# Kernel tuning notes

Hardware: AMD Instinct MI355X
Metric: run time of the kernel (lower is better)

Reference implementation:

```python
import jax, jax.numpy as jnp
from jax import lax

D_MODEL = 2048
BATCH = 4
SEQ = 2048
DEPTH = 2
DEC_BATCH = 128
DEC_SEQ = 4
PAST_LEN = 16384

HGRN_WIDTH = D_MODEL // 2
HGRN_HEAD_DIM = 128
HGRN_HEADS = HGRN_WIDTH // HGRN_HEAD_DIM
HGRN_CHUNK = 64
POOL_WIDTH = D_MODEL - HGRN_WIDTH
POOL_WINDOWS = (2, 4, 8, 16)
POOL_GROUPS = len(POOL_WINDOWS)
POOL_GROUP_DIM = POOL_WIDTH // POOL_GROUPS
POOL_BUF = max(POOL_WINDOWS) - 1
IN_PROJ_WIDTH = 4 * HGRN_WIDTH + POOL_WIDTH
PEER_HEADS = 8
PEER_N_KEYS = 128
PEER_N_EXPERTS = PEER_N_KEYS ** 2
PEER_TOPK = 16
PEER_QUERY_DIM = 256
PEER_HALF = PEER_QUERY_DIM // 2
PEER_BLOCK = 128
N_MOD = 6
EPS = 1e-6


def rmsnorm(x, g):
    xf = x.astype(jnp.float32)
    y = xf * lax.rsqrt(jnp.mean(xf * xf, axis=-1, keepdims=True) + EPS)
    return (y * g.astype(jnp.float32)).astype(x.dtype)


def modulate(x, shift, scale):
    return x * (1 + scale[:, None]) + shift[:, None]


def hgrn2_chunked(q, k, v, log_f, s0, chunk):
    dt = v.dtype
    B, T, H, DK = q.shape
    DV = v.shape[-1]
    n = -(-T // chunk)
    pad = n * chunk - T

    def prep(a):
        a = jnp.pad(a.astype(jnp.float32), ((0, 0), (0, pad), (0, 0), (0, 0)))
        return a.reshape(B, n, chunk, H, a.shape[-1]).swapaxes(0, 1)

    mask = jnp.tril(jnp.ones((chunk, chunk), dtype=bool))[None, :, :, None, None]

    def step(S, inp):
        qc, kc, vc, gc = inp
        G = jnp.cumsum(gc, axis=1)
        o_inter = jnp.einsum('bthk,bhkv->bthv', qc * jnp.exp(G), S)
        diff = G[:, :, None] - G[:, None, :]
        decay = jnp.exp(jnp.where(mask, diff, -jnp.inf))
        A = jnp.einsum('bthk,bshk,btshk->bths', qc, kc, decay)
        o_intra = jnp.einsum('bths,bshv->bthv', A, vc)
        g_end = G[:, -1]
        k_dec = kc * jnp.exp(g_end[:, None] - G)
        S_new = jnp.exp(g_end)[..., None] * S + jnp.einsum('bshk,bshv->bhkv', k_dec, vc)
        return S_new, o_inter + o_intra

    S_fin, o = lax.scan(step, s0.astype(jnp.float32), (prep(q), prep(k), prep(v), prep(log_f)))
    o = o.swapaxes(0, 1).reshape(B, n * chunk, H, DV)[:, :T]
    return o.astype(dt), S_fin.astype(s0.dtype)


def multiscale_pool(v, buf, start_pos):
    B, T, W = v.shape
    full = jnp.concatenate([buf.astype(v.dtype), v], axis=1)
    cs = jnp.pad(jnp.cumsum(full.astype(jnp.float32), axis=1), ((0, 0), (1, 0), (0, 0)))
    pos = start_pos + jnp.arange(T, dtype=jnp.int32)
    vf = v.astype(jnp.float32)
    outs = []
    for gi, w in enumerate(POOL_WINDOWS):
        sl = slice(gi * POOL_GROUP_DIM, (gi + 1) * POOL_GROUP_DIM)
        hi = cs[:, POOL_BUF + 1:POOL_BUF + 1 + T, sl]
        lo = cs[:, POOL_BUF + 1 - w:POOL_BUF + 1 - w + T, sl]
        cnt = jnp.minimum(w, pos + 1).astype(jnp.float32)
        outs.append((hi - lo) / cnt[None, :, None] - vf[..., sl])
    pooled = jnp.stack(outs, axis=2)
    return pooled, full[:, -POOL_BUF:]


def peer_ffn(h, wq, keys, u_tab, v_tab):
    B, T, D = h.shape
    N = B * T
    xt = h.reshape(N, D)
    qry = (xt @ wq).reshape(N, PEER_HEADS, 2, PEER_HALF).astype(jnp.float32)
    qry = qry * lax.rsqrt(jnp.mean(qry * qry, axis=-1, keepdims=True) + EPS)
    scores = jnp.einsum('nhpd,hpkd->nhpk', qry, keys.astype(jnp.float32))
    s1, i1 = lax.top_k(scores[:, :, 0], PEER_TOPK)
    s2, i2 = lax.top_k(scores[:, :, 1], PEER_TOPK)
    cand = (s1[..., :, None] + s2[..., None, :]).reshape(N, PEER_HEADS, PEER_TOPK * PEER_TOPK)
    cidx = (i1[..., :, None] * PEER_N_KEYS + i2[..., None, :]).reshape(N, PEER_HEADS, PEER_TOPK * PEER_TOPK)
    top_s, top_pos = lax.top_k(cand, PEER_TOPK)
    eidx = jnp.take_along_axis(cidx, top_pos, axis=-1)
    gate = jax.nn.softmax(top_s, axis=-1).astype(h.dtype)
    nb = -(-N // PEER_BLOCK)
    pad = nb * PEER_BLOCK - N
    xb = jnp.pad(xt, ((0, pad), (0, 0))).reshape(nb, PEER_BLOCK, D)
    eb = jnp.pad(eidx, ((0, pad), (0, 0), (0, 0))).reshape(nb, PEER_BLOCK, PEER_HEADS, PEER_TOPK)
    gb = jnp.pad(gate, ((0, pad), (0, 0), (0, 0))).reshape(nb, PEER_BLOCK, PEER_HEADS, PEER_TOPK)

    def block(args):
        xs, es, gs = args
        u = u_tab[es]
        a = jax.nn.gelu(jnp.einsum('bd,bhkd->bhk', xs, u), approximate=False) * gs
        return jnp.einsum('bhk,bhkd->bd', a, v_tab[es])

    out = lax.map(block, (xb, eb, gb)).reshape(nb * PEER_BLOCK, D)[:N]
    return out.reshape(B, T, D)


def hybrid_layer(x, c, hgrn_state, pool_buf, start_pos, lb, w_ada, b_ada, norm1_g, norm2_g,
                 w_in, w_out, hgrn_norm_g, pool_w, pool_b, pool_scale,
                 peer_wq, peer_keys, peer_u, peer_v):
    B, T, D = x.shape
    mod = jax.nn.silu(c) @ w_ada + b_ada
    sh1, sc1, g1, sh2, sc2, g2 = jnp.split(mod, N_MOD, axis=-1)
    h = modulate(rmsnorm(x, norm1_g), sh1, sc1)
    z = h @ w_in
    zq, zf, zi, zg, zp = jnp.split(
        z, [HGRN_WIDTH, 2 * HGRN_WIDTH, 3 * HGRN_WIDTH, 4 * HGRN_WIDTH], axis=-1)

    def heads(a):
        return a.reshape(B, T, HGRN_HEADS, HGRN_HEAD_DIM)

    q = jax.nn.silu(heads(zq))
    zf32 = heads(zf).astype(jnp.float32)
    lbh = lb.reshape(HGRN_HEADS, HGRN_HEAD_DIM).astype(jnp.float32)
    log_f = jnp.logaddexp(jnp.log(lbh), jnp.log1p(-lbh) + jax.nn.log_sigmoid(zf32))
    k = (1 - lbh) * jax.nn.sigmoid(-zf32)
    o, new_state = hgrn2_chunked(q, k, heads(zi), log_f, hgrn_state, min(HGRN_CHUNK, T))
    o_a = (rmsnorm(o, hgrn_norm_g) * jax.nn.silu(heads(zg))).reshape(B, T, HGRN_WIDTH)

    pooled, new_buf = multiscale_pool(zp, pool_buf, start_pos)
    pooled = pooled.astype(x.dtype)
    o_b = (jnp.einsum('btgi,gio->btgo', pooled, pool_w)
           + pool_b.reshape(POOL_GROUPS, POOL_GROUP_DIM)) * pool_scale.reshape(POOL_GROUPS, POOL_GROUP_DIM)
    o_b = o_b.reshape(B, T, POOL_WIDTH)

    mix = jnp.concatenate([o_a, o_b], axis=-1) @ w_out
    x = x + g1[:, None] * mix

    h2 = modulate(rmsnorm(x, norm2_g), sh2, sc2)
    x = x + g2[:, None] * peer_ffn(h2, peer_wq, peer_keys, peer_u, peer_v)
    return x, new_state, new_buf


def setup_inputs(seed: int = 0) -> dict:
    key = jax.random.key(seed)
    ks = jax.random.split(key, 24)

    def nrm(k, shape, scale):
        return jax.random.normal(k, shape, jnp.float32) * scale

    D = D_MODEL
    return {
        "x_prompt": nrm(ks[0], (BATCH, SEQ, D), 1.0),
        "x_sample": nrm(ks[1], (DEC_BATCH, DEC_SEQ, D), 1.0),
        "c_prompt": nrm(ks[2], (BATCH, D), 1.0),
        "c_sample": nrm(ks[3], (DEC_BATCH, D), 1.0),
        "state_hgrn": nrm(ks[4], (DEPTH, DEC_BATCH, HGRN_HEADS, HGRN_HEAD_DIM, HGRN_HEAD_DIM), 0.2),
        "state_pool": nrm(ks[5], (DEPTH, DEC_BATCH, POOL_BUF, POOL_WIDTH), 1.0),
        "w_ada": nrm(ks[6], (DEPTH, D, N_MOD * D), 0.5 * D ** -0.5),
        "b_ada": nrm(ks[7], (DEPTH, N_MOD * D), 0.01),
        "norm1_g": 1.0 + nrm(ks[8], (DEPTH, D), 0.02),
        "norm2_g": 1.0 + nrm(ks[9], (DEPTH, D), 0.02),
        "w_in": nrm(ks[10], (DEPTH, D, IN_PROJ_WIDTH), D ** -0.5),
        "w_out": nrm(ks[11], (DEPTH, D, D), D ** -0.5),
        "lb_logits": nrm(ks[12], (DEPTH, HGRN_WIDTH), 1.0),
        "hgrn_norm_g": 1.0 + nrm(ks[13], (DEPTH, HGRN_HEAD_DIM), 0.02),
        "pool_w": nrm(ks[14], (DEPTH, POOL_GROUPS, POOL_GROUP_DIM, POOL_GROUP_DIM), POOL_GROUP_DIM ** -0.5),
        "pool_b": nrm(ks[15], (DEPTH, POOL_WIDTH), 0.01),
        "pool_scale": 1.0 + nrm(ks[16], (DEPTH, POOL_WIDTH), 0.02),
        "peer_wq": nrm(ks[17], (DEPTH, D, PEER_HEADS * PEER_QUERY_DIM), D ** -0.5),
        "peer_keys": nrm(ks[18], (DEPTH, PEER_HEADS, 2, PEER_N_KEYS, PEER_HALF), PEER_HALF ** -0.5),
        "peer_u": nrm(ks[19], (DEPTH, PEER_N_EXPERTS, D), D ** -0.5),
        "peer_v": nrm(ks[20], (DEPTH, PEER_N_EXPERTS, D), PEER_HEADS ** -0.5),
        "final_g": 1.0 + nrm(ks[21], (D,), 0.02),
        "w_ada_final": nrm(ks[22], (D, 2 * D), 0.5 * D ** -0.5),
        "b_ada_final": nrm(ks[23], (2 * D,), 0.01),
    }


def reference(x_prompt, x_sample, c_prompt, c_sample, state_hgrn, state_pool,
              w_ada, b_ada, norm1_g, norm2_g, w_in, w_out, lb_logits, hgrn_norm_g,
              pool_w, pool_b, pool_scale, peer_wq, peer_keys, peer_u, peer_v,
              final_g, w_ada_final, b_ada_final):
    lb_all = jnp.cumsum(jax.nn.softmax(lb_logits.astype(jnp.float32), axis=0), axis=0)
    lb_all = lb_all - lb_all[0:1]

    zero_state = jnp.zeros((BATCH, HGRN_HEADS, HGRN_HEAD_DIM, HGRN_HEAD_DIM), x_prompt.dtype)
    zero_buf = jnp.zeros((BATCH, POOL_BUF, POOL_WIDTH), x_prompt.dtype)

    xp, xs = x_prompt, x_sample
    sp_list, bp_list, ss_list, bs_list = [], [], [], []
    for l in range(DEPTH):
        w = (lb_all[l], w_ada[l], b_ada[l], norm1_g[l], norm2_g[l], w_in[l], w_out[l],
             hgrn_norm_g[l], pool_w[l], pool_b[l], pool_scale[l],
             peer_wq[l], peer_keys[l], peer_u[l], peer_v[l])
        xp, sp, bp = hybrid_layer(xp, c_prompt, zero_state, zero_buf, 0, *w)
        xs, ss, bs = hybrid_layer(xs, c_sample, state_hgrn[l], state_pool[l], PAST_LEN, *w)
        sp_list.append(sp)
        bp_list.append(bp)
        ss_list.append(ss)
        bs_list.append(bs)

    def final_norm(x, c):
        mod = jax.nn.silu(c) @ w_ada_final + b_ada_final
        sh, sc = jnp.split(mod, 2, axis=-1)
        return modulate(rmsnorm(x, final_g), sh, sc)

    y_prompt = final_norm(xp, c_prompt)
    y_sample = final_norm(xs, c_sample)
    return (y_prompt, y_sample, jnp.stack(sp_list), jnp.stack(bp_list), jnp.stack(ss_list), jnp.stack(bs_list))
```

## Files before the change

kernel.hip:

```cpp
#ifndef HIPEMU
#include <hip/hip_runtime.h>
#include <cstdio>
#endif
#include <stdint.h>

#ifndef CFG_PB
#define CFG_PB 4
#define CFG_SEQ 2048
#define CFG_DB 128
#endif

#ifdef HIPEMU
#define DEV inline
#define LAS
#define READLANE_I(v, l) emu_readlane((v), (l))
#define READLANE_F(v, l) emu_readlane_f((v), (l))
#define MFMA_BF16(a, b, c) emu_mfma_bf16_16x16x32((a), (b), (c))
#define MFMA_F32(a, b, c) emu_mfma_f32_16x16x4((a), (b), (c))
#define SDOT8(a, b, c) emu_sdot8((a), (b), (c))
#define __expf expf
#define __logf logf
#else
#define DEV __device__ __forceinline__
#define LAS __attribute__((address_space(3)))
// ... 407 lines not shown
        }
#pragma unroll
        for (int i = 0; i < 4; ++i)
#pragma unroll
            for (int j = 0; j < 4; ++j)
#pragma unroll
                for (int r = 0; r < 4; ++r) part[(w * 64 + 16 * i + 4 * g + r) * 68 + 16 * j + c16] = acc[i][j][r];
        __syncthreads();
        {
            const int row = tid >> 3, c8 = (tid & 7) * 8; f32x4 s0 = (f32x4){0.f, 0.f, 0.f, 0.f}, s1 = s0;
#pragma unroll
            for (int ww = 0; ww < 8; ++ww) { s0 += *(const f32x4*)(part + (ww * 64 + row) * 68 + c8); s1 += *(const f32x4*)(part + (ww * 64 + row) * 68 + c8 + 4); }
            if (r0 + row < NTOK) f(r0 + row, n0 + c8, s0, s1);
        }
        __syncthreads();
    }
}
struct SmallResid { const float* xlo; const float* xhi; const bf16_t* x16; const float* gmod; bf16_t* out;
    DEV void operator()(int row, int col, f32x4 v0, f32x4 v1) const { const float* gr = gmod + (size_t)tok_batch(row) * MODW + col; f32x4 x0, x1;
        if (x16) { const u32x4 xw = *(const u32x4*)(x16 + (size_t)row * D + col); x0 = (f32x4){lo16(xw.x), hi16(xw.x), lo16(xw.y), hi16(xw.y)}; x1 = (f32x4){lo16(xw.z), hi16(xw.z), lo16(xw.w), hi16(xw.w)}; }
        else { const float* xr = (row < NP ? xlo + (size_t)row * D : xhi + (size_t)(row - NP) * D) + col; x0 = *(const f32x4*)xr; x1 = *(const f32x4*)(xr + 4); }
        const f32x4 o0 = x0 + *(const f32x4*)gr * v0, o1 = x1 + *(const f32x4*)(gr + 4) * v1;
        u32x4 ow; ow.x = pack2(o0[0], o0[1]); ow.y = pack2(o0[2], o0[3]); ow.z = pack2(o1[0], o1[1]); ow.w = pack2(o1[2], o1[3]); *(u32x4*)(out + (size_t)row * D + col) = ow; } };
struct SmallF32 { float* out; DEV void operator()(int row, int col, f32x4 v0, f32x4 v1) const { float* o = out + (size_t)row * D + col; *(f32x4*)o = v0; *(f32x4*)(o + 4) = v1; } };

DEV void transpose_tile(const float* src, int ld_src, bf16_t* dst, int ld_dst, float* tile) {
    const int tid = threadIdx.x;
#pragma unroll
    for (int i = 0; i < 2; ++i) { const int idx = tid + i * 512, r = idx >> 4, c4 = idx & 15; const f32x4 v = *(const f32x4*)(src + (size_t)r * ld_src + c4 * 4);
        float* t = tile + r * 65 + c4 * 4; t[0] = v[0]; t[1] = v[1]; t[2] = v[2]; t[3] = v[3]; }
    __syncthreads();
    const int n = tid >> 3, kg = tid & 7; const float* t = tile + (kg * 8) * 65 + n;
    u32x4 w; w.x = pack2(t[0], t[65]); w.y = pack2(t[2 * 65], t[3 * 65]); w.z = pack2(t[4 * 65], t[5 * 65]); w.w = pack2(t[6 * 65], t[7 * 65]);
    *(u32x4*)(dst + (size_t)n * ld_dst + kg * 8) = w;
    __syncthreads();
}
constexpr int ADA_UNITS = MODW / 128, ADA_RT = (NC + 15) / 16, ADA_AS = 72;
DEV void ada_direct_unit(const Params& p, int unit, unsigned char* lds) {
    const int tid = threadIdx.x, lane = tid & 63, w = wave_id(), rho = lane & 15, gam = lane >> 4;
    const int n0 = unit * 128;
    const float* W; const float* bias; int ldw, cw;
    if (n0 < NMOD) { W = p.w_ada; bias = p.b_ada; ldw = NMOD; cw = n0; }
    else if (n0 < 2 * NMOD) { W = p.w_ada + (size_t)D * NMOD; bias = p.b_ada + NMOD; ldw = NMOD; cw = n0 - NMOD; }
    else { W = p.w_ada_final; bias = p.b_ada_final; ldw = 2 * D; cw = n0 - 2 * NMOD; }
    const float* wu = W + cw + 16 * w; const unsigned loff = (unsigned)(8 * gam * ldw + rho);
    bf16_t* As = (bf16_t*)lds;
// ... 91 lines not shown
    const size_t gt = (size_t)blockIdx.x * 512 + tid, gs = (size_t)gridDim.x * 512;
    if (part == 1) {
        constexpr int NADA = ADA_UNITS;
        const int vend = tbl_deferred() ? TBL_VP1 : 4 * NE, R1 = vend - 2048;
        const bool uneven = (int)gridDim.x > NADA + 16;
        for (int seg = 0; seg < 2; ++seg) {
            int gw, nw, r_lo, r_hi;
            if (!uneven) { if (seg) break; gw = blockIdx.x * 8 + wave_id(); nw = gridDim.x * 8; r_lo = 0; r_hi = vend; }
            else if (seg == 0) { gw = blockIdx.x * 8 + wave_id(); nw = gridDim.x * 8; r_lo = 0; r_hi = R1; }
            else { if ((int)blockIdx.x < NADA) break; gw = ((int)blockIdx.x - NADA) * 8 + wave_id(); nw = ((int)gridDim.x - NADA) * 8; r_lo = R1; r_hi = vend; }
            for (int vr = r_lo + gw; vr < r_hi; vr += nw) table_row_to_fp8(p, vr, tid & 63);
        }
    }
    if (part == 0) for (size_t i = gt; i < (size_t)256 * D / 8; i += gs) {
        const int row = (int)(i / (D / 8)), c8 = (int)(i % (D / 8)) * 8; u32x4 w = (u32x4){0u, 0u, 0u, 0u};
        if (row < NC) { const float* s = (row < PB ? p.c_prompt + (size_t)row * D : p.c_sample + (size_t)(row - PB) * D) + c8;
            const f32x4 a = *(const f32x4*)s, b = *(const f32x4*)(s + 4);
            w.x = pack2(siluf_(a[0]), siluf_(a[1])); w.y = pack2(siluf_(a[2]), siluf_(a[3])); w.z = pack2(siluf_(b[0]), siluf_(b[1])); w.w = pack2(siluf_(b[2]), siluf_(b[3])); }
        *(u32x4*)(p.csil + i * 8) = w;
    }
}

DEV void phase_norm(const Params& p, const float* xlo, const float* xhi, const bf16_t* x16, const float* gn, int sh_off, int sc_off, bf16_t* obf, float* of32, unsigned* hd, float* hs) {
    const int lane = threadIdx.x & 63, gw = blockIdx.x * 8 + wave_id(), nw = gridDim.x * 8;
    for (int t = gw; t < NTOK; t += nw) {
        const float* xr = x16 ? nullptr : (t < NP ? xlo + (size_t)t * D : xhi + (size_t)(t - NP) * D);
        const float* mrow = p.modbuf + (size_t)tok_batch(t) * MODW;
        f32x4 v[8]; float ss = 0.f;
#pragma unroll
        for (int c = 0; c < 4; ++c) { const int col = c * 512 + lane * 8;
            if (x16) { const u32x4 xw = *(const u32x4*)(x16 + (size_t)t * D + col); v[2 * c] = (f32x4){lo16(xw.x), hi16(xw.x), lo16(xw.y), hi16(xw.y)}; v[2 * c + 1] = (f32x4){lo16(xw.z), hi16(xw.z), lo16(xw.w), hi16(xw.w)}; }
            else { v[2 * c] = *(const f32x4*)(xr + col); v[2 * c + 1] = *(const f32x4*)(xr + col + 4); }
#pragma unroll
            for (int j = 0; j < 4; ++j) ss += v[2 * c][j] * v[2 * c][j] + v[2 * c + 1][j] * v[2 * c + 1][j]; }
        ss = wave_sum(ss);
        const float rstd = rsqrtf(ss * (1.0f / D) + EPS);
#pragma unroll
        for (int c = 0; c < 4; ++c) { const int col = c * 512 + lane * 8; f32x4 y[2];
#pragma unroll
            for (int q = 0; q < 2; ++q) { const f32x4 g4 = *(const f32x4*)(gn + col + 4 * q), sc = *(const f32x4*)(mrow + sc_off + col + 4 * q), sh = *(const f32x4*)(mrow + sh_off + col + 4 * q);
                y[q] = (v[2 * c + q] * rstd) * g4 * (sc + 1.0f) + sh; }
            if (obf) { u32x4 w; w.x = pack2(y[0][0], y[0][1]); w.y = pack2(y[0][2], y[0][3]); w.z = pack2(y[1][0], y[1][1]); w.w = pack2(y[1][2], y[1][3]); *(u32x4*)(obf + (size_t)t * D + col) = w; }
            else { *(f32x4*)(of32 + (size_t)t * D + col) = y[0]; *(f32x4*)(of32 + (size_t)t * D + col + 4) = y[1]; }
            if (hd) {
                float am = fmaxf(fmaxf(fmaxf(fabsf(y[0][0]), fabsf(y[0][1])), fmaxf(fabsf(y[0][2]), fabsf(y[0][3]))), fmaxf(fmaxf(fabsf(y[1][0]), fabsf(y[1][1])), fmaxf(fabsf(y[1][2]), fabsf(y[1][3]))));
                am = fmaxf(am, DPP_XOR1(am)); am = fmaxf(am, DPP_XOR2(am));
                const float sc = am > 0.f ? 119.0f / am : 1.0f; unsigned w1 = 0u, w0 = 0u;
#pragma unroll
                for (int jj = 0; jj < 8; ++jj) { const int hq = (int)rintf(y[jj >> 2][jj & 3] * sc), d1 = (hq + 8) >> 4, d0 = hq - 16 * d1; w1 |= ((unsigned)d1 & 15u) << (4 * jj); w0 |= ((unsigned)d0 & 15u) << (4 * jj); }
                const size_t blk = (size_t)t * 64 + c * 16 + (lane >> 2);
                hd[blk * 8 + (lane & 3)] = w1; hd[blk * 8 + 4 + (lane & 3)] = w0;
                if ((lane & 3) == 0) hs[blk] = am > 0.f ? am * (1.0f / 119.0f) : 1.0f; }
        }
    }
}

namespace hg {
constexpr int QS = 136, VS = 72;
constexpr int O_QT = 0, O_QH = O_QT + 64 * QS * 2, O_KT = O_QH + 64 * QS * 2, O_KDT = O_KT + 160 * QS * 2, O_VT = O_KDT + 128 * VS * 2,
              O_AB = O_VT + 128 * VS * 2, O_GS = O_AB + 64 * VS * 2, O_END = O_GS + 4 * 128 * 4;
constexpr int OS = 132;
static_assert(O_END <= 163840 - 64, "HGRN LDS layout too large");
constexpr int NCHUNK = SEQ / 64, NUNIT = PB * HH * NCHUNK;
}
DEV int kt_rowbase(int i) { return i == 0 ? 0 : (i == 1 ? 16 : (i == 2 ? 48 : 96)); }

DEV void hgrn_pre_unit(const Params& p, int l, int unit, unsigned char* lds) {
    using namespace hg;
    const int tid = threadIdx.x, lane = tid & 63, w = tid >> 6, g = lane >> 4, c16 = lane & 15;
    const int c = unit % NCHUNK, bh = unit / NCHUNK, b = bh / HH, h = bh % HH;
    bf16_t* Qt = (bf16_t*)(lds + O_QT); bf16_t* Qh = (bf16_t*)(lds + O_QH); bf16_t* Kt = (bf16_t*)(lds + O_KT);
    bf16_t* Kdt = (bf16_t*)(lds + O_KDT); bf16_t* Vt = (bf16_t*)(lds + O_VT); bf16_t* Ab = (bf16_t*)(lds + O_AB); float* Gs = (float*)(lds + O_GS);
    const int kk = tid & 127, sj = tid >> 7;
    float lbv = 0.f;
    if (l > 0) lbv = sigmoidf_(p.lb_logits[HH * HD + h * HD + kk] - p.lb_logits[h * HD + kk]);
    const float oml = 1.0f - lbv;
    for (int i = tid; i < 64 * VS / 2; i += 512) ((unsigned*)Ab)[i] = 0u;
    const size_t row0 = (size_t)b * SEQ + c * 64;
    float Gl[16], qv[16], kv[16];
// ... 232 lines not shown
        for (int j = 0; j < 4; ++j) q[j] = (j <= t && j < wnd) ? *(const u32x4*)(p.z + (size_t)(NP + bb * DSEQ + t - j) * ZW + 4096 + c) : (u32x4){0u, 0u, 0u, 0u};
#pragma unroll
        for (int j = 1; j < 16; ++j) {
            const int back = j - t;
            const bool use = (back >= 1) && (j < wnd);
            const float* srow = sp + (size_t)(PBUF - (use ? back : 1)) * PW;
            sa[j - 1] = use ? *(const f32x4*)srow : (f32x4){0.f, 0.f, 0.f, 0.f}; sb[j - 1] = use ? *(const f32x4*)(srow + 4) : (f32x4){0.f, 0.f, 0.f, 0.f};
        }
#pragma unroll
        for (int j = 0; j < 4; ++j) { sum[0] += (f32x2){lo16(q[j].x), hi16(q[j].x)}; sum[1] += (f32x2){lo16(q[j].y), hi16(q[j].y)}; sum[2] += (f32x2){lo16(q[j].z), hi16(q[j].z)}; sum[3] += (f32x2){lo16(q[j].w), hi16(q[j].w)}; }
#pragma unroll
        for (int j = 0; j < 15; ++j) { sum[0] += (f32x2){sa[j][0], sa[j][1]}; sum[1] += (f32x2){sa[j][2], sa[j][3]}; sum[2] += (f32x2){sb[j][0], sb[j][1]}; sum[3] += (f32x2){sb[j][2], sb[j][3]}; }
        cur[0] = lo16(q[0].x); cur[1] = hi16(q[0].x); cur[2] = lo16(q[0].y); cur[3] = hi16(q[0].y); cur[4] = lo16(q[0].z); cur[5] = hi16(q[0].z); cur[6] = lo16(q[0].w); cur[7] = hi16(q[0].w);
        float* ob = p.out + OFF_PS + (size_t)(l * DB + bb) * PBUF * PW + c;
        { float* o = ob + (size_t)(11 + t) * PW; *(f32x4*)o = (f32x4){cur[0], cur[1], cur[2], cur[3]}; *(f32x4*)(o + 4) = (f32x4){cur[4], cur[5], cur[6], cur[7]}; }
        for (int i = t; i < 11; i += 4) { const float* s2 = sp + (size_t)(4 + i) * PW; float* o = ob + (size_t)i * PW; *(f32x4*)o = *(const f32x4*)s2; *(f32x4*)(o + 4) = *(const f32x4*)(s2 + 4); }
    }
    const float inv = 1.0f / cnt;
    u32x4 w; w.x = pack2(sum[0][0] * inv - cur[0], sum[0][1] * inv - cur[1]); w.y = pack2(sum[1][0] * inv - cur[2], sum[1][1] * inv - cur[3]);
    w.z = pack2(sum[2][0] * inv - cur[4], sum[2][1] * inv - cur[5]); w.w = pack2(sum[3][0] * inv - cur[6], sum[3][1] * inv - cur[7]);
    *(u32x4*)(p.pooled + ((size_t)gi * MPAD + r) * 256 + (c & 255)) = w;
}

#ifndef PROBE_SUB
#define PROBE_SUB 0
#endif
DEV void phase_mix1(const Params& p, int l, unsigned char* lds) {
    for (int rep = 0; rep < (PROBE_SUB == 1 ? 2 : 1); ++rep) for (int u = blockIdx.x; u < hg::NUNIT; u += gridDim.x) hgrn_pre_unit(p, l, u, lds);
    for (int rep = 0; rep < (PROBE_SUB == 2 ? 2 : 1); ++rep) for (int u = blockIdx.x; u < DB * HH; u += gridDim.x) hgrn_sample_unit(p, l, u, lds);
    for (int rep = 0; rep < (PROBE_SUB == 3 ? 2 : 1); ++rep) for (int u = blockIdx.x; u < (NTOK + 3) / 4; u += gridDim.x) pool_pre_unit(p, l, u);
}
DEV void phase_mix2(const Params& p, int l) { for (int u = blockIdx.x; u < PB * HH * 8; u += gridDim.x) hgrn_scan_unit(p, l, u); }
DEV void phase_mix3(const Params& p, int l, unsigned char* lds) { for (int u = blockIdx.x; u < hg::NUNIT; u += gridDim.x) hgrn_post_unit(p, l, u, lds); }

#ifdef HIPEMU
#define MBCNT(mask) __builtin_popcountll((mask) & ((1ull << emu_lane()) - 1ull))
#define POPC64(m) __builtin_popcountll(m)
#else
#define MBCNT(mask) ((int)__builtin_amdgcn_mbcnt_hi((unsigned)((mask) >> 32), __builtin_amdgcn_mbcnt_lo((unsigned)(mask), 0u)))
#define POPC64(m) __popcll(m)
#endif
DEV unsigned fkey(float f) { const unsigned u = __float_as_uint(f); return u ^ ((unsigned)((int)u >> 31) | 0x80000000u); }
DEV unsigned long long lowest_n_bits(unsigned long long m, int n) { unsigned long long r = 0ull; while (n > 0 && m) { const unsigned long long b = m & (~m + 1ull); r |= b; m ^= b; --n; } return r; }
#ifdef HIPEMU
#define DPPU_XOR1(v) __shfl((v), emu_lane() ^ 1)
#define DPPU_XOR2(v) __shfl((v), emu_lane() ^ 2)
#define DPPU_HMIRROR(v) __shfl((v), (emu_lane() & ~7) | (7 - (emu_lane() & 7)))
#else
template <int CTRL> DEV unsigned dpp_u(unsigned v) { return (unsigned)__builtin_amdgcn_update_dpp(0, (int)v, CTRL, 0xf, 0xf, true); }
#define DPPU_XOR1(v) dpp_u<0xB1>(v)
#define DPPU_XOR2(v) dpp_u<0x4E>(v)
#define DPPU_HMIRROR(v) dpp_u<0x141>(v)
#endif
// ... 42 lines not shown
        unsigned eqm = 0u;
#pragma unroll
        for (int i = 0; i < NK; ++i) eqm |= (k[i] == R) ? (1u << i) : 0u;
        const unsigned eqc = (unsigned)__builtin_popcount(eqm), before = group_excl_prefix<GL>(eqc, sub);
        unsigned take = need > before ? need - before : 0u; if (take > eqc) take = eqc;
        if (!active) take = 0u;
        while (take > 0u) { const unsigned b = eqm & (~eqm + 1u); mask |= b; eqm ^= b; --take; }
    }
    if (!active) mask = 0u;
    pos0 = group_excl_prefix<GL>((unsigned)__builtin_popcount(mask), sub);
    return mask;
}
#ifdef HIPEMU
template <int J> DEV unsigned row_bcast_u(unsigned v) { return __shfl(v, (emu_lane() & ~15) | J); }
#else
template <int J> DEV unsigned row_bcast_u(unsigned v) { return (unsigned)__builtin_amdgcn_update_dpp(0, (int)v, 0x150 + J, 0xf, 0xf, true); }
#endif
template <int J> struct RowRank { static DEV unsigned run(unsigned v, int l16) { const unsigned b = row_bcast_u<J>(v); return (((b > v) || (b == v && J < l16)) ? 1u : 0u) + RowRank<J - 1>::run(v, l16); } };
template <> struct RowRank<-1> { static DEV unsigned run(unsigned, int) { return 0u; } };
struct CandTab { unsigned char ij[56]; };
DEV CandTab make_cand_tab() { CandTab t{}; int n = 0; for (int i = 0; i < 16; ++i) for (int j = 0; j < 16 / (i + 1); ++j) t.ij[n++] = (unsigned char)(i * 16 + j); for (; n < 56; ++n) t.ij[n] = 255; return t; }
constexpr int SEL_NT = 4;
constexpr int SEL_RS = 144;
DEV void select_step(const Params& p, int l, int tt0, int tstride, int ntile, int h, unsigned char* lds, const bf16x8 (&kh)[2][4], const bf16x8 (&kl)[2][4]) {
    const int tid = threadIdx.x, lane = tid & 63, w = tid >> 6, g = lane >> 4, c16 = lane & 15;
    constexpr int NTK = SEL_NT * 16;
    constexpr int QRS = 264;
    bf16_t* qh = (bf16_t*)lds;
    bf16_t* ql = qh + NTK * QRS;
    float* sc = (float*)(ql + NTK * QRS);
    float* ts = sc + 2 * NTK * SEL_RS;
    int* ti = (int*)(ts + 2 * NTK * 16);
    unsigned char* ctab = (unsigned char*)(ti + 2 * NTK * 16);
    if (tid == 0) { const CandTab t = make_cand_tab(); for (int n = 0; n < 56; ++n) ctab[n] = t.ij[n]; }
#pragma unroll
    for (int k = 0; k < SEL_NT; ++k) {
        const int tk = tid >> 5, part = tid & 31; const int tok = (tt0 + k * tstride) * 16 + tk;
        f32x4 a = (f32x4){0.f, 0.f, 0.f, 0.f}, b2 = a;
        if (k < ntile && tok < NTOK) { const float* q = p.qry + (size_t)tok * D + h * 256 + part * 8; a = *(const f32x4*)q; b2 = *(const f32x4*)(q + 4); }
        float ss = a[0] * a[0] + a[1] * a[1] + a[2] * a[2] + a[3] * a[3] + b2[0] * b2[0] + b2[1] * b2[1] + b2[2] * b2[2] + b2[3] * b2[3];
        ss += __shfl_xor(ss, 1); ss += __shfl_xor(ss, 2); ss += __shfl_xor(ss, 4); ss += __shfl_xor(ss, 8);
        const float rn = rsqrtf(ss * (1.0f / 128.0f) + EPS);
        const float v[8] = {a[0] * rn, a[1] * rn, a[2] * rn, a[3] * rn, b2[0] * rn, b2[1] * rn, b2[2] * rn, b2[3] * rn};
        unsigned hi[4], lo[4];
#pragma unroll
        for (int j = 0; j < 4; ++j) { hi[j] = pack2(v[2 * j], v[2 * j + 1]); lo[j] = pack2(v[2 * j] - lo16(hi[j]), v[2 * j + 1] - hi16(hi[j])); }
        *(u32x4*)(qh + (k * 16 + tk) * QRS + part * 8) = (u32x4){hi[0], hi[1], hi[2], hi[3]}; *(u32x4*)(ql + (k * 16 + tk) * QRS + part * 8) = (u32x4){lo[0], lo[1], lo[2], lo[3]};
    }
    __syncthreads();
    for (int k = 0; k < ntile; ++k) {
#pragma unroll
        for (int ph = 0; ph < 2; ++ph) {
            f32x4 acc = (f32x4){0.f, 0.f, 0.f, 0.f};
#pragma unroll
            for (int ks = 0; ks < 4; ++ks) {
                const bf16x8 ah = *(const bf16x8*)(qh + (k * 16 + c16) * QRS + ph * 128 + 32 * ks + 8 * g), al = *(const bf16x8*)(ql + (k * 16 + c16) * QRS + ph * 128 + 32 * ks + 8 * g);
                acc = MFMA_BF16(al, kh[ph][ks], acc); acc = MFMA_BF16(ah, kl[ph][ks], acc); acc = MFMA_BF16(ah, kh[ph][ks], acc);
            }
            const int kidx = 16 * w + c16;
#pragma unroll
            for (int r = 0; r < 4; ++r) sc[(ph * NTK + k * 16 + 4 * g + r) * SEL_RS + (kidx >> 5) * 36 + (kidx & 31)] = acc[r];
        }
    }
    __syncthreads();
    {
        const int row = tid >> 2, sub = tid & 3; const bool active = ((row % NTK) >> 4) < ntile;
        unsigned k[32];
#pragma unroll
        for (int i4 = 0; i4 < 8; ++i4) { const f32x4 v = *(const f32x4*)(sc + row * SEL_RS + sub * 36 + 4 * i4); k[4 * i4] = fkey(v[0]); k[4 * i4 + 1] = fkey(v[1]); k[4 * i4 + 2] = fkey(v[2]); k[4 * i4 + 3] = fkey(v[3]); }
        unsigned pos; const unsigned mask = group_top16<4, 32>(k, active, sub, pos);
#pragma unroll
// ... 34 lines not shown
        if ((tk >> 4) < ntile && tok < NTOK) { const size_t o = (size_t)tok * 128 + h * 16 + slot;
            p.eidx[o] = (unsigned short)e; p.gate[o] = ex / sm; }
    }
    __syncthreads();
}
DEV void phase_select(const Params& p, int l, unsigned char* lds) {
    const int ntt = (NTOK + 15) / 16, lane = threadIdx.x & 63, w = threadIdx.x >> 6, g = lane >> 4, c16 = lane & 15;
    const bool fixed = (gridDim.x % 8u) == 0u;
    const int nq = fixed ? (int)(gridDim.x >> 3) : 1;
    for (int hh = 0; hh < (fixed ? 1 : 8); ++hh) {
        const int h = fixed ? (int)(blockIdx.x & 7) : hh;
        bf16x8 kh[2][4], kl[2][4];
#pragma unroll
        for (int ph = 0; ph < 2; ++ph)
#pragma unroll
            for (int ks = 0; ks < 4; ++ks) { const float* kr = p.peer_keys + ((size_t)((l * 8 + h) * 2 + ph) * 128 + 16 * w + c16) * 128 + 32 * ks + 8 * g;
                const f32x4 a = *(const f32x4*)kr, b2 = *(const f32x4*)(kr + 4); const float v[8] = {a[0], a[1], a[2], a[3], b2[0], b2[1], b2[2], b2[3]};
                u32x4 hi, lo; unsigned hw[4], lw[4];
#pragma unroll
                for (int j = 0; j < 4; ++j) { hw[j] = pack2(v[2 * j], v[2 * j + 1]); lw[j] = pack2(v[2 * j] - lo16(hw[j]), v[2 * j + 1] - hi16(hw[j])); }
                hi = (u32x4){hw[0], hw[1], hw[2], hw[3]}; lo = (u32x4){lw[0], lw[1], lw[2], lw[3]};
                kh[ph][ks] = __builtin_bit_cast(bf16x8, hi); kl[ph][ks] = __builtin_bit_cast(bf16x8, lo); }
        const int first = fixed ? (int)(blockIdx.x >> 3) : (int)blockIdx.x, stride = fixed ? nq : (int)gridDim.x;
        for (int tt0 = first; tt0 < ntt; tt0 += SEL_NT * stride) {
            int ntile = 0;
#pragma unroll
            for (int k = 0; k < SEL_NT; ++k) if (tt0 + k * stride < ntt) ntile = k + 1;
            select_step(p, l, tt0, stride, ntile, h, lds, kh, kl);
        }
    }
}

constexpr int PEER_TB = 272;
struct PeerDeal { int xs_first, xs_step, t_begin, t_end; };
DEV PeerDeal peer_deal() {
    PeerDeal d; const bool sl = (gridDim.x % 8u) == 0u;
    const int nranks = sl ? (int)(gridDim.x >> 3) : (int)gridDim.x, rank = sl ? (int)(blockIdx.x >> 3) : (int)blockIdx.x, tpr = (NTOK + nranks - 1) / nranks;
    d.xs_first = sl ? (int)(blockIdx.x & 7) : 0; d.xs_step = sl ? 8 : 1; d.t_begin = rank * tpr; d.t_end = d.t_begin + tpr < NTOK ? d.t_begin + tpr : NTOK;
    return d;
}
struct PeerTok { u32x4 e0, e1, d1, d0; float hs; };
DEV void peer_fetch_u(const Params& p, int t, int blk, int g8, PeerTok& k) {
    const u32x4* ep = (const u32x4*)(p.eidx + (size_t)t * 128 + 16 * g8); k.e0 = ep[0]; k.e1 = ep[1];
    const u32x4* hp = (const u32x4*)(p.hd + ((size_t)t * 64 + blk) * 8); k.d1 = hp[0]; k.d0 = hp[1]; k.hs = p.hs[(size_t)t * 64 + blk];
}
DEV void phase_peer_u(const Params& p, int l, unsigned char* lds) {
    const int lane = threadIdx.x & 63, w = wave_id(), j8 = lane & 7, g8 = lane >> 3;
    const bool b2 = (j8 & 4) != 0, b1 = (j8 & 2) != 0, b0 = (j8 & 1) != 0;
    const PeerDeal dl = peer_deal();
    const unsigned char* U = p.u8 + (size_t)l * NE * (D / 2);
    for (int xs = dl.xs_first; xs < 8; xs += dl.xs_step) {
        const int blk = 8 * xs + j8;
        const unsigned char* Us = U + (size_t)xs * NE * 128; const unsigned joff = 16u * (unsigned)j8;
        PeerTok nx; if (dl.t_begin + w < dl.t_end) peer_fetch_u(p, dl.t_begin + w, blk, g8, nx);
        for (int t = dl.t_begin + w; t < dl.t_end; t += 8) {
            const PeerTok cu = nx;
            const unsigned ew[8] = {cu.e0.x, cu.e0.y, cu.e0.z, cu.e0.w, cu.e1.x, cu.e1.y, cu.e1.z, cu.e1.w}; unsigned ev[16];
#pragma unroll
            for (int i = 0; i < 8; ++i) { ev[2 * i] = ew[i] & 0xffffu; ev[2 * i + 1] = ew[i] >> 16; }
            u32x4 q[16];
#pragma unroll
            for (int i = 0; i < 16; ++i) q[i] = *(const u32x4*)(Us + (ev[i] * 128u + joff));
            if (t + 8 < dl.t_end) peer_fetch_u(p, t + 8, blk, g8, nx);
            float ps[16];
#pragma unroll
            for (int i = 0; i < 16; ++i) {
                int a1 = SDOT8(q[i].x, cu.d1.x, 0), a0 = SDOT8(q[i].x, cu.d0.x, 0);
                a1 = SDOT8(q[i].y, cu.d1.y, a1); a0 = SDOT8(q[i].y, cu.d0.y, a0);
                a1 = SDOT8(q[i].z, cu.d1.z, a1); a0 = SDOT8(q[i].z, cu.d0.z, a0);
                a1 = SDOT8(q[i].w, cu.d1.w, a1); a0 = SDOT8(q[i].w, cu.d0.w, a0);
                ps[i] = (float)(a1 * 16 + a0) * cu.hs; }
            float q8[8], q4[4], q2[2];
#pragma unroll
            for (int k = 0; k < 8; ++k) { const float keep = b2 ? ps[8 + k] : ps[k], send = b2 ? ps[k] : ps[8 + k]; q8[k] = keep + DPP_HMIRROR(send); }
#pragma unroll
            for (int k = 0; k < 4; ++k) { const float keep = b1 ? q8[4 + k] : q8[k], send = b1 ? q8[k] : q8[4 + k]; q4[k] = keep + DPP_XOR2(send); }
#pragma unroll
            for (int k = 0; k < 2; ++k) { const float keep = b0 ? q4[2 + k] : q4[k], send = b0 ? q4[k] : q4[2 + k]; q2[k] = keep + DPP_XOR1(send); }
            float* dst = p.part + ((size_t)t * 8 + xs) * 128 + 16 * g8 + 2 * j8; *(f32x2*)dst = (f32x2){q2[0], q2[1]};
        }
    }
}
DEV void phase_peer_c(const Params& p, int l) {
    const size_t n = (size_t)NTOK * 128, gs = (size_t)gridDim.x * 512;
    for (size_t i = (size_t)blockIdx.x * 512 + threadIdx.x; i < n; i += gs) {
        const size_t t = i >> 7; const int pr = (int)(i & 127); float sacc = 0.f;
// ... 163 lines not shown
    if (IN(1)) { LOADP(); phase_convert(p, lds, 1); GRID_BAR(); }
#define LAYER(l) do { \
        constexpr int base = 2 + 12 * (l); \
        if (IN(base + 0)) { for (int rep = 0; rep < DUP_N(base + 0); ++rep) { LOADP(); phase_norm(p, p.x_prompt, p.x_sample, (l) == 0 ? (const bf16_t*)nullptr : p.xb, p.norm1_g + (l) * D, (l) * NMOD + 0 * D, (l) * NMOD + 1 * D, p.hA, nullptr, nullptr, nullptr); GRID_BAR(); } } \
        if (IN(base + 1)) { for (int rep = 0; rep < DUP_N(base + 1); ++rep) { LOADP(); \
            pg8::Gemm g{p.hA, p.wt_in + (size_t)(l) * ZW * D, MPAD, ZW, D}; pg8::StaticOrder S; S.init(MPAD, ZW, gridDim.x, blockIdx.x); \
            pg8::EpiBf16 E{p.z, ZW}; \
            pg8::gemm_phase<pg8::EpiBf16, pg8::StaticOrder>(GLDS, g, S, E); } } \
        if (IN(base + 1)) { LOADP(); phase_tbl_slot(p, (l)); GRID_BAR(); } \
        if (IN(base + 2)) { for (int rep = 0; rep < DUP_N(base + 2); ++rep) { LOADP(); phase_mix1(p, (l), lds); GRID_BAR(); } } \
        if (IN(base + 3)) { for (int rep = 0; rep < DUP_N(base + 3); ++rep) { LOADP(); phase_mix2(p, (l)); GRID_BAR(); } } \
        if (IN(base + 4)) { LOADP(); phase_mix3(p, (l), lds); } \
        if (IN(base + 4)) { LOADP(); \
            pg8::Gemm g{p.pooled, p.wt_pool + (size_t)(l) * 1024 * 256, 4 * MPAD, 1024, 256}; pg8::PoolOrder S{(int)gridDim.x, (int)(gridDim.x - 1 - blockIdx.x)}; \
            pg8::EpiPool E{p.cat, p.pool_b + (l) * PW, p.pool_scale + (l) * PW}; \
            pg8::gemm_phase<pg8::EpiPool, pg8::PoolOrder>(GLDS, g, S, E); \
            GRID_BAR(); } \
        if (IN(base + 5)) { for (int rep = 0; rep < DUP_N(base + 5); ++rep) { LOADP(); \
            pg8::Gemm g{p.cat, p.wt_out + (size_t)(l) * D * D, MBIG, D, D}; pg8::StaticOrder S; S.init(MBIG, D, gridDim.x, blockIdx.x); \
            pg8::EpiResid E{p.x_prompt, p.x_sample, (l) == 0 ? (const bf16_t*)nullptr : p.xb, p.modbuf + (l) * NMOD + 2 * D, p.xa}; \
            pg8::gemm_phase<pg8::EpiResid, pg8::StaticOrder>(GLDS, g, S, E); \
            { SmallResid sf{E.xlo, E.xhi, E.x16, E.gmod, E.out}; small_gemm(p.cat, p.wt_out + (size_t)(l) * D * D, D, lds, sf); } \
            GRID_BAR(); } } \
        if (IN(base + 6)) { for (int rep = 0; rep < DUP_N(base + 6); ++rep) { LOADP(); phase_norm(p, nullptr, nullptr, p.xa, p.norm2_g + (l) * D, (l) * NMOD + 3 * D, (l) * NMOD + 4 * D, p.hB, nullptr, p.hd, p.hs); GRID_BAR(); } } \
        if (IN(base + 7)) { for (int rep = 0; rep < DUP_N(base + 7); ++rep) { LOADP(); \
            pg8::Gemm g{p.hB, p.wt_q + (size_t)(l) * D * D, MBIG, D, D}; pg8::StaticOrder S; S.init(MBIG, D, gridDim.x, blockIdx.x); \
            pg8::EpiF32 E{p.qry, D}; \
            pg8::gemm_phase<pg8::EpiF32, pg8::StaticOrder>(GLDS, g, S, E); \
            { SmallF32 sf{p.qry}; small_gemm(p.hB, p.wt_q + (size_t)(l) * D * D, D, lds, sf); } \
            GRID_BAR(); } } \
        if (IN(base + 8)) { for (int rep = 0; rep < DUP_N(base + 8); ++rep) { LOADP(); phase_select(p, (l), lds); GRID_BAR(); } } \
        if (IN(base + 9)) { for (int rep = 0; rep < DUP_N(base + 9); ++rep) { LOADP(); phase_peer_u(p, (l), lds); GRID_BAR(); } } \
        if (IN(base + 10)) { LOADP(); phase_peer_c(p, (l)); GRID_BAR(); } \
        if (IN(base + 11)) { for (int rep = 0; rep < DUP_N(base + 11); ++rep) { LOADP(); phase_peer_v(p, (l), lds); GRID_BAR(); } } \
    } while (0)
    LAYER(0);
    LAYER(1);
    if (IN(26)) { LOADP(); phase_norm(p, nullptr, nullptr, p.xb, p.final_g, 2 * NMOD, 2 * NMOD + D, nullptr, p.out + OFF_Y, nullptr, nullptr); }
#undef LAYER
#undef IN
#undef GRID_BAR
#undef GLDS
#undef LOADP
}

struct WsLayout { size_t bar, modbuf, csil, wt_ada, wt_in, wt_out, wt_q, wt_pool, u8, v8, su, sv, hd, hs, part, hg_oin, hg_ds, hg_gam, hg_qh, hg_sc, hA, hB, z, pooled, cat, xa, xb, qry, eidx, gate, ab16, end; };
static WsLayout ws_layout() {
    WsLayout L; size_t o = 0;
    auto take = [&](size_t bytes) { const size_t r = o; o += (bytes + 255) & ~(size_t)255; return r; };
    L.bar = take(16384);
    L.modbuf = take((size_t)256 * MODW * 4);
    L.csil = take((size_t)256 * D * 2);
    L.wt_ada = take((size_t)MODW * D * 2);
    L.wt_in = take((size_t)2 * ZW * D * 2);
    L.wt_out = take((size_t)2 * D * D * 2);
    L.wt_q = take((size_t)2 * D * D * 2);
    L.wt_pool = take((size_t)2 * 1024 * 256 * 2);
    L.u8 = take((size_t)2 * NE * D);
    L.v8 = take((size_t)2 * NE * D);
    L.su = take((size_t)2 * NE * 8 * 4);
    L.sv = take((size_t)2 * NE * 4);
// ... 63 lines not shown
```

Measured before the change: 2.083 ms.

## Prefetch rows in norm/select/peer phases, store queries as bf16, tile pooling

Several independent changes land together. The norm phase now gives each block a contiguous token range and prefetches the next row into registers. Query projection output is stored as bf16 instead of fp32, and the select phase prefetches query tiles one step ahead. PEER-U gathers rows a stage deeper, pooling for prompt tokens uses a 4-token sliding-window kernel per wave, and HGRN pre/sample work is interleaved across odd and even blocks. These aim to hide memory latency and halve query traffic, at the cost of more register pressure and bf16 rounding of queries before top-k selection.

```diff
diff --git a/kernel.hip b/kernel.hip
--- a/kernel.hip
+++ b/kernel.hip
@@ -453,6 +453,8 @@
         else { const float* xr = (row < NP ? xlo + (size_t)row * D : xhi + (size_t)(row - NP) * D) + col; x0 = *(const f32x4*)xr; x1 = *(const f32x4*)(xr + 4); }
         const f32x4 o0 = x0 + *(const f32x4*)gr * v0, o1 = x1 + *(const f32x4*)(gr + 4) * v1;
         u32x4 ow; ow.x = pack2(o0[0], o0[1]); ow.y = pack2(o0[2], o0[3]); ow.z = pack2(o1[0], o1[1]); ow.w = pack2(o1[2], o1[3]); *(u32x4*)(out + (size_t)row * D + col) = ow; } };
+struct SmallBf16 { bf16_t* out; DEV void operator()(int row, int col, f32x4 v0, f32x4 v1) const {
+        u32x4 ow; ow.x = pack2(v0[0], v0[1]); ow.y = pack2(v0[2], v0[3]); ow.z = pack2(v1[0], v1[1]); ow.w = pack2(v1[2], v1[3]); *(u32x4*)(out + (size_t)row * D + col) = ow; } };
 struct SmallF32 { float* out; DEV void operator()(int row, int col, f32x4 v0, f32x4 v1) const { float* o = out + (size_t)row * D + col; *(f32x4*)o = v0; *(f32x4*)(o + 4) = v1; } };
 
 DEV void transpose_tile(const float* src, int ld_src, bf16_t* dst, int ld_dst, float* tile) {
@@ -590,17 +592,25 @@
 }
 
 DEV void phase_norm(const Params& p, const float* xlo, const float* xhi, const bf16_t* x16, const float* gn, int sh_off, int sc_off, bf16_t* obf, float* of32, unsigned* hd, float* hs) {
-    const int lane = threadIdx.x & 63, gw = blockIdx.x * 8 + wave_id(), nw = gridDim.x * 8;
-    for (int t = gw; t < NTOK; t += nw) {
-        const float* xr = x16 ? nullptr : (t < NP ? xlo + (size_t)t * D : xhi + (size_t)(t - NP) * D);
+    const int lane = threadIdx.x & 63, tpw = (NTOK + (int)gridDim.x - 1) / (int)gridDim.x, t_lo = (int)blockIdx.x * tpw, t_hi = t_lo + tpw < NTOK ? t_lo + tpw : NTOK, gw = t_lo + wave_id();
+    u32x4 nb[4]; f32x4 nf[8];
+#define NORM_LOAD(tt) do { const int t_ = (tt); \
+        if (x16) { _Pragma("unroll") for (int c = 0; c < 4; ++c) nb[c] = *(const u32x4*)(x16 + (size_t)t_ * D + c * 512 + lane * 8); } \
+        else { const float* xr_ = t_ < NP ? xlo + (size_t)t_ * D : xhi + (size_t)(t_ - NP) * D; \
+            _Pragma("unroll") for (int c = 0; c < 4; ++c) { nf[2 * c] = *(const f32x4*)(xr_ + c * 512 + lane * 8); nf[2 * c + 1] = *(const f32x4*)(xr_ + c * 512 + lane * 8 + 4); } } } while (0)
+    NORM_LOAD(gw < NTOK ? gw : NTOK - 1);
+    for (int t = gw; t < t_hi; t += 8) {
         const float* mrow = p.modbuf + (size_t)tok_batch(t) * MODW;
         f32x4 v[8]; float ss = 0.f;
 #pragma unroll
-        for (int c = 0; c < 4; ++c) { const int col = c * 512 + lane * 8;
-            if (x16) { const u32x4 xw = *(const u32x4*)(x16 + (size_t)t * D + col); v[2 * c] = (f32x4){lo16(xw.x), hi16(xw.x), lo16(xw.y), hi16(xw.y)}; v[2 * c + 1] = (f32x4){lo16(xw.z), hi16(xw.z), lo16(xw.w), hi16(xw.w)}; }
-            else { v[2 * c] = *(const f32x4*)(xr + col); v[2 * c + 1] = *(const f32x4*)(xr + col + 4); }
-#pragma unroll
-            for (int j = 0; j < 4; ++j) ss += v[2 * c][j] * v[2 * c][j] + v[2 * c + 1][j] * v[2 * c + 1][j]; }
+        for (int c = 0; c < 4; ++c) {
+            if (x16) { const u32x4 xw = nb[c]; v[2 * c] = (f32x4){lo16(xw.x), hi16(xw.x), lo16(xw.y), hi16(xw.y)}; v[2 * c + 1] = (f32x4){lo16(xw.z), hi16(xw.z), lo16(xw.w), hi16(xw.w)}; }
+            else { v[2 * c] = nf[2 * c]; v[2 * c + 1] = nf[2 * c + 1]; } }
+        NORM_LOAD(t + 8 < t_hi ? t + 8 : t);
+#pragma unroll
+        for (int c = 0; c < 4; ++c)
+#pragma unroll
+            for (int j = 0; j < 4; ++j) ss += v[2 * c][j] * v[2 * c][j] + v[2 * c + 1][j] * v[2 * c + 1][j];
         ss = wave_sum(ss);
         const float rstd = rsqrtf(ss * (1.0f / D) + EPS);
 #pragma unroll
@@ -623,6 +633,7 @@
     }
 }
 
+#undef NORM_LOAD
 namespace hg {
 constexpr int QS = 136, VS = 72;
 constexpr int O_QT = 0, O_QH = O_QT + 64 * QS * 2, O_KT = O_QH + 64 * QS * 2, O_KDT = O_KT + 160 * QS * 2, O_VT = O_KDT + 128 * VS * 2,
@@ -901,13 +912,48 @@
     *(u32x4*)(p.pooled + ((size_t)gi * MPAD + r) * 256 + (c & 255)) = w;
 }
 
+template <int W> DEV void pool_quad(const Params& p, int l, int r0, int gi, int c) {
+    const int t0 = r0 % SEQ;
+    u32x4 q[W + 3];
+#pragma unroll
+    for (int k = 0; k < W + 3; ++k) q[k] = (t0 + 3 - k >= 0) ? *(const u32x4*)(p.z + (size_t)(r0 + 3 - k) * ZW + 4096 + c) : (u32x4){0u, 0u, 0u, 0u};
+    f32x2 sum[4] = {{0.f, 0.f}, {0.f, 0.f}, {0.f, 0.f}, {0.f, 0.f}};
+#pragma unroll
+    for (int k = 3; k < W + 3; ++k) { sum[0] += (f32x2){lo16(q[k].x), hi16(q[k].x)}; sum[1] += (f32x2){lo16(q[k].y), hi16(q[k].y)}; sum[2] += (f32x2){lo16(q[k].z), hi16(q[k].z)}; sum[3] += (f32x2){lo16(q[k].w), hi16(q[k].w)}; }
+#pragma unroll
+    for (int i = 0; i < 4; ++i) {
+        if (i > 0) {
+            const u32x4 a = q[3 - i], b = q[3 - i + W];
+            sum[0] += (f32x2){lo16(a.x), hi16(a.x)} - (f32x2){lo16(b.x), hi16(b.x)}; sum[1] += (f32x2){lo16(a.y), hi16(a.y)} - (f32x2){lo16(b.y), hi16(b.y)};
+            sum[2] += (f32x2){lo16(a.z), hi16(a.z)} - (f32x2){lo16(b.z), hi16(b.z)}; sum[3] += (f32x2){lo16(a.w), hi16(a.w)} - (f32x2){lo16(b.w), hi16(b.w)};
+        }
+        const u32x4 cq = q[3 - i];
+        const float cur[8] = {lo16(cq.x), hi16(cq.x), lo16(cq.y), hi16(cq.y), lo16(cq.z), hi16(cq.z), lo16(cq.w), hi16(cq.w)};
+        const int r = r0 + i, t = t0 + i, n = W < t + 1 ? W : t + 1; const float inv = 1.0f / (float)n;
+        if (t >= SEQ - PBUF) { float* o = p.out + OFF_PP + ((size_t)(l * PB + r / SEQ) * PBUF + (t - (SEQ - PBUF))) * PW + c;
+            *(f32x4*)o = (f32x4){cur[0], cur[1], cur[2], cur[3]}; *(f32x4*)(o + 4) = (f32x4){cur[4], cur[5], cur[6], cur[7]}; }
+        u32x4 w; w.x = pack2(sum[0][0] * inv - cur[0], sum[0][1] * inv - cur[1]); w.y = pack2(sum[1][0] * inv - cur[2], sum[1][1] * inv - cur[3]);
+        w.z = pack2(sum[2][0] * inv - cur[4], sum[2][1] * inv - cur[5]); w.w = pack2(sum[3][0] * inv - cur[6], sum[3][1] * inv - cur[7]);
+        *(u32x4*)(p.pooled + ((size_t)gi * MPAD + r) * 256 + (c & 255)) = w;
+    }
+}
+DEV void pool_tile16(const Params& p, int l, int unit) {
+    const int lane = threadIdx.x & 63, w8 = wave_id(), gi = w8 & 3, tk = ((w8 >> 2) << 1) | (lane >> 5), c = (gi * 32 + (lane & 31)) * 8;
+    const int r0 = unit * 16 + tk * 4;
+    if (gi == 0) pool_quad<2>(p, l, r0, 0, c); else if (gi == 1) pool_quad<4>(p, l, r0, 1, c); else if (gi == 2) pool_quad<8>(p, l, r0, 2, c); else pool_quad<16>(p, l, r0, 3, c);
+}
+
 #ifndef PROBE_SUB
 #define PROBE_SUB 0
 #endif
 DEV void phase_mix1(const Params& p, int l, unsigned char* lds) {
-    for (int rep = 0; rep < (PROBE_SUB == 1 ? 2 : 1); ++rep) for (int u = blockIdx.x; u < hg::NUNIT; u += gridDim.x) hgrn_pre_unit(p, l, u, lds);
-    for (int rep = 0; rep < (PROBE_SUB == 2 ? 2 : 1); ++rep) for (int u = blockIdx.x; u < DB * HH; u += gridDim.x) hgrn_sample_unit(p, l, u, lds);
-    for (int rep = 0; rep < (PROBE_SUB == 3 ? 2 : 1); ++rep) for (int u = blockIdx.x; u < (NTOK + 3) / 4; u += gridDim.x) pool_pre_unit(p, l, u);
+    const bool odd = (blockIdx.x & 1u) != 0u;
+    for (int s = 0; s < 2; ++s) {
+        if ((s == 0) != odd) { for (int u = blockIdx.x; u < hg::NUNIT; u += gridDim.x) hgrn_pre_unit(p, l, u, lds); }
+        else { for (int u = blockIdx.x; u < DB * HH; u += gridDim.x) hgrn_sample_unit(p, l, u, lds); }
+    }
+    for (int u = blockIdx.x; u < NP / 16; u += gridDim.x) pool_tile16(p, l, u);
+    for (int u = NP / 4 + blockIdx.x; u < (NTOK + 3) / 4; u += gridDim.x) pool_pre_unit(p, l, u);
 }
 DEV void phase_mix2(const Params& p, int l) { for (int u = blockIdx.x; u < PB * HH * 8; u += gridDim.x) hgrn_scan_unit(p, l, u); }
 DEV void phase_mix3(const Params& p, int l, unsigned char* lds) { for (int u = blockIdx.x; u < hg::NUNIT; u += gridDim.x) hgrn_post_unit(p, l, u, lds); }
@@ -996,7 +1042,13 @@
 DEV CandTab make_cand_tab() { CandTab t{}; int n = 0; for (int i = 0; i < 16; ++i) for (int j = 0; j < 16 / (i + 1); ++j) t.ij[n++] = (unsigned char)(i * 16 + j); for (; n < 56; ++n) t.ij[n] = 255; return t; }
 constexpr int SEL_NT = 4;
 constexpr int SEL_RS = 144;
-DEV void select_step(const Params& p, int l, int tt0, int tstride, int ntile, int h, unsigned char* lds, const bf16x8 (&kh)[2][4], const bf16x8 (&kl)[2][4]) {
+DEV void select_fetch(const Params& p, int h, int tt0, int tstride, int ntt, u32x4 (&qn)[SEL_NT]) {
+    const int tk = threadIdx.x >> 5, part = threadIdx.x & 31;
+#pragma unroll
+    for (int k = 0; k < SEL_NT; ++k) { const int tile = tt0 + k * tstride, tok = tile * 16 + tk;
+        qn[k] = (tile < ntt && tok < NTOK) ? *(const u32x4*)((const bf16_t*)p.qry + (size_t)tok * D + h * 256 + part * 8) : (u32x4){0u, 0u, 0u, 0u}; }
+}
+DEV void select_step(const Params& p, int l, int tt0, int tstride, int ntile, int ntt, int h, unsigned char* lds, const bf16x8 (&kh)[2][4], const bf16x8 (&kl)[2][4], u32x4 (&qn)[SEL_NT]) {
     const int tid = threadIdx.x, lane = tid & 63, w = tid >> 6, g = lane >> 4, c16 = lane & 15;
     constexpr int NTK = SEL_NT * 16;
     constexpr int QRS = 264;
@@ -1010,8 +1062,8 @@
 #pragma unroll
     for (int k = 0; k < SEL_NT; ++k) {
         const int tk = tid >> 5, part = tid & 31; const int tok = (tt0 + k * tstride) * 16 + tk;
-        f32x4 a = (f32x4){0.f, 0.f, 0.f, 0.f}, b2 = a;
-        if (k < ntile && tok < NTOK) { const float* q = p.qry + (size_t)tok * D + h * 256 + part * 8; a = *(const f32x4*)q; b2 = *(const f32x4*)(q + 4); }
+        const u32x4 qw = qn[k];
+        const f32x4 a = (f32x4){lo16(qw.x), hi16(qw.x), lo16(qw.y), hi16(qw.y)}, b2 = (f32x4){lo16(qw.z), hi16(qw.z), lo16(qw.w), hi16(qw.w)};
         float ss = a[0] * a[0] + a[1] * a[1] + a[2] * a[2] + a[3] * a[3] + b2[0] * b2[0] + b2[1] * b2[1] + b2[2] * b2[2] + b2[3] * b2[3];
         ss += __shfl_xor(ss, 1); ss += __shfl_xor(ss, 2); ss += __shfl_xor(ss, 4); ss += __shfl_xor(ss, 8);
         const float rn = rsqrtf(ss * (1.0f / 128.0f) + EPS);
@@ -1021,6 +1073,7 @@
         for (int j = 0; j < 4; ++j) { hi[j] = pack2(v[2 * j], v[2 * j + 1]); lo[j] = pack2(v[2 * j] - lo16(hi[j]), v[2 * j + 1] - hi16(hi[j])); }
         *(u32x4*)(qh + (k * 16 + tk) * QRS + part * 8) = (u32x4){hi[0], hi[1], hi[2], hi[3]}; *(u32x4*)(ql + (k * 16 + tk) * QRS + part * 8) = (u32x4){lo[0], lo[1], lo[2], lo[3]};
     }
+    select_fetch(p, h, tt0 + SEL_NT * tstride, tstride, ntt, qn);
     __syncthreads();
     for (int k = 0; k < ntile; ++k) {
 #pragma unroll
@@ -1101,11 +1154,13 @@
                 hi = (u32x4){hw[0], hw[1], hw[2], hw[3]}; lo = (u32x4){lw[0], lw[1], lw[2], lw[3]};
                 kh[ph][ks] = __builtin_bit_cast(bf16x8, hi); kl[ph][ks] = __builtin_bit_cast(bf16x8, lo); }
         const int first = fixed ? (int)(blockIdx.x >> 3) : (int)blockIdx.x, stride = fixed ? nq : (int)gridDim.x;
+        u32x4 qn[SEL_NT];
+        select_fetch(p, h, first, stride, ntt, qn);
         for (int tt0 = first; tt0 < ntt; tt0 += SEL_NT * stride) {
             int ntile = 0;
 #pragma unroll
             for (int k = 0; k < SEL_NT; ++k) if (tt0 + k * stride < ntt) ntile = k + 1;
-            select_step(p, l, tt0, stride, ntile, h, lds, kh, kl);
+            select_step(p, l, tt0, stride, ntile, ntt, h, lds, kh, kl, qn);
         }
     }
 }
@@ -1123,24 +1178,36 @@
     const u32x4* ep = (const u32x4*)(p.eidx + (size_t)t * 128 + 16 * g8); k.e0 = ep[0]; k.e1 = ep[1];
     const u32x4* hp = (const u32x4*)(p.hd + ((size_t)t * 64 + blk) * 8); k.d1 = hp[0]; k.d0 = hp[1]; k.hs = p.hs[(size_t)t * 64 + blk];
 }
+DEV void peer_rows_u(const unsigned char* Us, unsigned joff, const PeerTok& k, u32x4 (&q)[16]) {
+    const unsigned ew[8] = {k.e0.x, k.e0.y, k.e0.z, k.e0.w, k.e1.x, k.e1.y, k.e1.z, k.e1.w}; unsigned ev[16];
+#pragma unroll
+    for (int i = 0; i < 8; ++i) { ev[2 * i] = ew[i] & 0xffffu; ev[2 * i + 1] = ew[i] >> 16; }
+#pragma unroll
+    for (int i = 0; i < 16; ++i) q[i] = *(const u32x4*)(Us + (ev[i] * 128u + joff));
+}
 DEV void phase_peer_u(const Params& p, int l, unsigned char* lds) {
     const int lane = threadIdx.x & 63, w = wave_id(), j8 = lane & 7, g8 = lane >> 3;
     const bool b2 = (j8 & 4) != 0, b1 = (j8 & 2) != 0, b0 = (j8 & 1) != 0;
     const PeerDeal dl = peer_deal();
     const unsigned char* U = p.u8 + (size_t)l * NE * (D / 2);
+    const int t0 = dl.t_begin + w;
+    if (t0 >= dl.t_end) return;
+    const int tl = t0 + ((dl.t_end - 1 - t0) / 8) * 8;
     for (int xs = dl.xs_first; xs < 8; xs += dl.xs_step) {
         const int blk = 8 * xs + j8;
         const unsigned char* Us = U + (size_t)xs * NE * 128; const unsigned joff = 16u * (unsigned)j8;
-        PeerTok nx; if (dl.t_begin + w < dl.t_end) peer_fetch_u(p, dl.t_begin + w, blk, g8, nx);
-        for (int t = dl.t_begin + w; t < dl.t_end; t += 8) {
-            const PeerTok cu = nx;
-            const unsigned ew[8] = {cu.e0.x, cu.e0.y, cu.e0.z, cu.e0.w, cu.e1.x, cu.e1.y, cu.e1.z, cu.e1.w}; unsigned ev[16];
-#pragma unroll
-            for (int i = 0; i < 8; ++i) { ev[2 * i] = ew[i] & 0xffffu; ev[2 * i + 1] = ew[i] >> 16; }
+        PeerTok m1, m2; u32x4 qn[16];
+        peer_fetch_u(p, t0, blk, g8, m1);
+        { const int ta = t0 + 8 < tl ? t0 + 8 : tl; peer_fetch_u(p, ta, blk, g8, m2); }
+        peer_rows_u(Us, joff, m1, qn);
+        for (int t = t0; t < dl.t_end; t += 8) {
+            const PeerTok cu = m1;
             u32x4 q[16];
 #pragma unroll
-            for (int i = 0; i < 16; ++i) q[i] = *(const u32x4*)(Us + (ev[i] * 128u + joff));
-            if (t + 8 < dl.t_end) peer_fetch_u(p, t + 8, blk, g8, nx);
+            for (int i = 0; i < 16; ++i) q[i] = qn[i];
+            m1 = m2;
+            peer_rows_u(Us, joff, m1, qn);
+            { const int tb = t + 16 < tl ? t + 16 : tl; peer_fetch_u(p, tb, blk, g8, m2); }
             float ps[16];
 #pragma unroll
             for (int i = 0; i < 16; ++i) {
@@ -1350,12 +1417,12 @@
             pg8::gemm_phase<pg8::EpiResid, pg8::StaticOrder>(GLDS, g, S, E); \
             { SmallResid sf{E.xlo, E.xhi, E.x16, E.gmod, E.out}; small_gemm(p.cat, p.wt_out + (size_t)(l) * D * D, D, lds, sf); } \
             GRID_BAR(); } } \
-        if (IN(base + 6)) { for (int rep = 0; rep < DUP_N(base + 6); ++rep) { LOADP(); phase_norm(p, nullptr, nullptr, p.xa, p.norm2_g + (l) * D, (l) * NMOD + 3 * D, (l) * NMOD + 4 * D, p.hB, nullptr, p.hd, p.hs); GRID_BAR(); } } \
+        if (IN(base + 6)) { for (int rep = 0; rep < DUP_N(base + 6); ++rep) { LOADP(); phase_norm(p, p.x_prompt, p.x_sample, p.xa, p.norm2_g + (l) * D, (l) * NMOD + 3 * D, (l) * NMOD + 4 * D, p.hB, nullptr, p.hd, p.hs); GRID_BAR(); } } \
         if (IN(base + 7)) { for (int rep = 0; rep < DUP_N(base + 7); ++rep) { LOADP(); \
             pg8::Gemm g{p.hB, p.wt_q + (size_t)(l) * D * D, MBIG, D, D}; pg8::StaticOrder S; S.init(MBIG, D, gridDim.x, blockIdx.x); \
-            pg8::EpiF32 E{p.qry, D}; \
-            pg8::gemm_phase<pg8::EpiF32, pg8::StaticOrder>(GLDS, g, S, E); \
-            { SmallF32 sf{p.qry}; small_gemm(p.hB, p.wt_q + (size_t)(l) * D * D, D, lds, sf); } \
+            pg8::EpiBf16 E{(bf16_t*)p.qry, D}; \
+            pg8::gemm_phase<pg8::EpiBf16, pg8::StaticOrder>(GLDS, g, S, E); \
+            { SmallBf16 sf{(bf16_t*)p.qry}; small_gemm(p.hB, p.wt_q + (size_t)(l) * D * D, D, lds, sf); } \
             GRID_BAR(); } } \
         if (IN(base + 8)) { for (int rep = 0; rep < DUP_N(base + 8); ++rep) { LOADP(); phase_select(p, (l), lds); GRID_BAR(); } } \
         if (IN(base + 9)) { for (int rep = 0; rep < DUP_N(base + 9); ++rep) { LOADP(); phase_peer_u(p, (l), lds); GRID_BAR(); } } \
@@ -1364,7 +1431,7 @@
     } while (0)
     LAYER(0);
     LAYER(1);
-    if (IN(26)) { LOADP(); phase_norm(p, nullptr, nullptr, p.xb, p.final_g, 2 * NMOD, 2 * NMOD + D, nullptr, p.out + OFF_Y, nullptr, nullptr); }
+    if (IN(26)) { LOADP(); phase_norm(p, p.x_prompt, p.x_sample, p.xb, p.final_g, 2 * NMOD, 2 * NMOD + D, nullptr, p.out + OFF_Y, nullptr, nullptr); }
 #undef LAYER
 #undef IN
 #undef GRID_BAR
```

New measurement: 2.029 ms (median of 2 runs). 2.6% less time.
